# Kernel optimization log

Hardware: AMD Instinct MI355X
Metric: run time of the kernel (lower is better)

The kernel has to match this reference:

```python
import math
import jax, jax.numpy as jnp
from jax import lax
import numpy as np

D_MODEL = 1024
BATCH = 2
SEQ = 8192
DEPTH = 2

GRID_W = 64
CTX_LEN = 256
SSM_WIDTH = 3 * D_MODEL // 8
SSM_GROUP = 16
SSM_GROUPS = SSM_WIDTH // SSM_GROUP
SSM_STATE = 64
FNET_WIDTH = D_MODEL // 4
FNET_GROUPS = 4
FNET_GROUP = FNET_WIDTH // FNET_GROUPS
HEAD_DIM = 64
NA_WIDTH = 3 * D_MODEL // 8
NA_HEADS = NA_WIDTH // HEAD_DIM
IN_WIDTH = SSM_WIDTH + FNET_WIDTH + 3 * NA_WIDTH
NA_ROWS_MAX = 8
NA_COLS = 16
RPB_ROWS = 2 * NA_ROWS_MAX - 1
RPB_COLS = 2 * NA_COLS - 1
ROPE_BASE = 10000.0
D_FF = -(-8 * D_MODEL // (3 * 256)) * 256
EPS = 1e-6


def rmsnorm(x, g):
    x32 = x.astype(jnp.float32)
    y = x32 * lax.rsqrt(jnp.mean(x32 * x32, axis=-1, keepdims=True) + EPS)
    return (y * g.astype(jnp.float32)).astype(x.dtype)


def modulate(x, shift, scale):
    return x * (1 + scale) + shift


def axial_rope(x, row, col):
    half = HEAD_DIM // 2
    quarter = half // 2
    freqs = ROPE_BASE ** (-jnp.arange(quarter, dtype=jnp.float32) / quarter)

    def rot(xs, pos):
        ang = pos.astype(jnp.float32)[:, None] * freqs
        cos = jnp.cos(ang)[None, :, None, :]
        sin = jnp.sin(ang)[None, :, None, :]
        x1, x2 = xs[..., :quarter], xs[..., quarter:]
        return jnp.concatenate([x1 * cos - x2 * sin, x2 * cos + x1 * sin], axis=-1)

    x32 = x.astype(jnp.float32)
    return jnp.concatenate([rot(x32[..., :half], row), rot(x32[..., half:], col)], axis=-1).astype(x.dtype)


def ssm_discretise(a_re, a_im, log_dt, b_re, b_im):
    lam = lax.complex(a_re.astype(jnp.float32), a_im.astype(jnp.float32))
    dt = jnp.exp(log_dt.astype(jnp.float32))[:, None]
    lam_bar = jnp.exp(lam * dt)
    bmat = lax.complex(b_re.astype(jnp.float32), b_im.astype(jnp.float32))
    b_bar = ((lam_bar - 1) / lam)[..., None] * bmat
    return lam_bar, b_bar


def ssm_scan(lam_bar, bu, h0, reverse):
    if h0 is not None:
        edge = -1 if reverse else 0
        bu = bu.at[:, edge].add(lam_bar * h0)
    a = jnp.broadcast_to(lam_bar, bu.shape)

    def combine(e1, e2):
        a1, b1 = e1
        a2, b2 = e2
        return a1 * a2, a2 * b1 + b2

    _, h = lax.associative_scan(combine, (a, bu), axis=1, reverse=reverse)
    return h


def s5_mixer(u, uc, a_re, a_im, log_dt, b_re, b_im, c_re, c_im, d_skip, w_glu, need_ctx_out):
    B, L, _ = u.shape
    Lc = uc.shape[1]
    u32 = u.astype(jnp.float32)
    uc32 = uc.astype(jnp.float32)
    ug = u32.reshape(B, L, SSM_GROUPS, SSM_GROUP).astype(jnp.complex64)
    ucg = uc32.reshape(B, Lc, SSM_GROUPS, SSM_GROUP).astype(jnp.complex64)
    dsk = d_skip.astype(jnp.float32)
    y = u32 * dsk
    yc = uc32 * dsk if need_ctx_out else None
    for direction in range(2):
        rev = direction == 1
        lam_bar, b_bar = ssm_discretise(a_re[direction], a_im[direction], log_dt[direction],
                                        b_re[direction], b_im[direction])
        cmat = lax.complex(c_re[direction].astype(jnp.float32), c_im[direction].astype(jnp.float32))
        hc = ssm_scan(lam_bar, jnp.einsum('gph,blgh->blgp', b_bar, ucg), None, rev)
        h0 = hc[:, 0] if rev else hc[:, -1]
        h = ssm_scan(lam_bar, jnp.einsum('gph,blgh->blgp', b_bar, ug), h0, rev)
        y = y + jnp.einsum('ghp,blgp->blgh', cmat, h).real.reshape(B, L, SSM_WIDTH)
        if need_ctx_out:
            yc = yc + jnp.einsum('ghp,blgp->blgh', cmat, hc).real.reshape(B, Lc, SSM_WIDTH)

    def glu(z):
        z = jax.nn.gelu(z).astype(u.dtype)
        return z * jax.nn.sigmoid(z @ w_glu)

    return glu(y), (glu(yc) if need_ctx_out else None)


def fnet_mixer(f, w_fourier):
    B, L, _ = f.shape
    fg = f.astype(jnp.float32).reshape(B, L, FNET_GROUPS, FNET_GROUP)
    mixed = jnp.fft.fft2(fg, axes=(1, 3), norm="ortho").real.reshape(B, L, FNET_WIDTH)
    return mixed.astype(f.dtype) @ w_fourier


def na_latent(q, k, v, kc, vc, rpb):
    B, L, H, d = q.shape
    R = L // GRID_W
    wr = min(NA_ROWS_MAX, R)
    nwin = wr * NA_COLS
    qg = q.reshape(B, R, GRID_W, H, d)
    kg = k.reshape(B, R, GRID_W, H, d)
    vg = v.reshape(B, R, GRID_W, H, d)
    cols = jnp.arange(GRID_W)
    col_start = jnp.clip(cols - NA_COLS // 2, 0, GRID_W - NA_COLS)
    col_idx = col_start[:, None] + jnp.arange(NA_COLS)
    dc = col_idx - cols[:, None] + (NA_COLS - 1)
    scale = d ** -0.5

    def row_block(args):
        r, q_row = args
        rs = jnp.clip(r - wr // 2, 0, R - wr)
        k_rows = lax.dynamic_slice_in_dim(kg, rs, wr, axis=1)
        v_rows = lax.dynamic_slice_in_dim(vg, rs, wr, axis=1)
        k_win = k_rows[:, :, col_idx]
        v_win = v_rows[:, :, col_idx]
        dr = rs + jnp.arange(wr) - r + (NA_ROWS_MAX - 1)
        bias = rpb[:, dr[:, None, None], dc[None]]
        bias = jnp.transpose(bias, (0, 2, 1, 3)).astype(jnp.float32)
        s_win = jnp.einsum('bqhd,bwqkhd->bhqwk', q_row, k_win).astype(jnp.float32) * scale + bias[None]
        s_win = s_win.reshape(B, H, GRID_W, nwin)
        s_ctx = jnp.einsum('bqhd,bchd->bhqc', q_row, kc).astype(jnp.float32) * scale
        p = jax.nn.softmax(jnp.concatenate([s_win, s_ctx], axis=-1), axis=-1).astype(q.dtype)
        p_win = p[..., :nwin].reshape(B, H, GRID_W, wr, NA_COLS)
        p_ctx = p[..., nwin:]
        return (jnp.einsum('bhqwk,bwqkhd->bqhd', p_win, v_win)
                + jnp.einsum('bhqc,bchd->bqhd', p_ctx, vc))

    o = lax.map(row_block, (jnp.arange(R), jnp.moveaxis(qg, 1, 0)))
    return jnp.moveaxis(o, 0, 1).reshape(B, L, H * d)


def na_context(qc, kc, vc):
    B, Lc, H, d = qc.shape
    s = jnp.einsum('bqhd,bkhd->bhqk', qc, kc).astype(jnp.float32) * d ** -0.5
    p = jax.nn.softmax(s, axis=-1).astype(qc.dtype)
    return jnp.einsum('bhqk,bkhd->bqhd', p, vc).reshape(B, Lc, H * d)


def swiglu(h, w_gate, w_up, w_down):
    return (jax.nn.silu(h @ w_gate) * (h @ w_up)) @ w_down


def trunk_layer(x, xc, c, c_ctx, row, col, w_mod, b_mod, g_pre_mix, g_post_mix, w_in,
                ssm_a_re, ssm_a_im, ssm_log_dt, ssm_b_re, ssm_b_im, ssm_c_re, ssm_c_im, ssm_d, w_glu,
                w_fourier, na_rpb, w_out, g_pre_ffn, g_post_ffn, w_ffn_gate, w_ffn_up, w_ffn_down, last):
    B, L, _ = x.shape
    Lc = xc.shape[1]
    mod = (jax.nn.silu(c) @ w_mod + b_mod)[:, None, :]
    mod_c = jax.nn.silu(c_ctx) @ w_mod + b_mod
    sh1, sc1, g1, sh2, sc2, g2 = jnp.split(mod, 6, axis=-1)
    sh1c, sc1c, g1c, sh2c, sc2c, g2c = jnp.split(mod_c, 6, axis=-1)

    h = modulate(rmsnorm(x, g_pre_mix), sh1, sc1) @ w_in
    hc = modulate(rmsnorm(xc, g_pre_mix), sh1c, sc1c) @ w_in
    splits = list(np.cumsum([SSM_WIDTH, FNET_WIDTH, NA_WIDTH, NA_WIDTH]))
    u, f, q, k, v = jnp.split(h, splits, axis=-1)
    uc, fc, qc, kc, vc = jnp.split(hc, splits, axis=-1)

    y_ssm, yc_ssm = s5_mixer(u, uc, ssm_a_re, ssm_a_im, ssm_log_dt, ssm_b_re, ssm_b_im,
                             ssm_c_re, ssm_c_im, ssm_d, w_glu, not last)
    y_fft = fnet_mixer(f, w_fourier)
    q = axial_rope(q.reshape(B, L, NA_HEADS, HEAD_DIM), row, col)
    k = axial_rope(k.reshape(B, L, NA_HEADS, HEAD_DIM), row, col)
    v = v.reshape(B, L, NA_HEADS, HEAD_DIM)
    kc = kc.reshape(B, Lc, NA_HEADS, HEAD_DIM)
    vc = vc.reshape(B, Lc, NA_HEADS, HEAD_DIM)
    y_na = na_latent(q, k, v, kc, vc, na_rpb)
    o = jnp.concatenate([y_ssm, y_fft, y_na], axis=-1) @ w_out
    x = x + g1 * rmsnorm(o, g_post_mix)
    if not last:
        y_fft_c = fnet_mixer(fc, w_fourier)
        y_na_c = na_context(qc.reshape(B, Lc, NA_HEADS, HEAD_DIM), kc, vc)
        oc = jnp.concatenate([yc_ssm, y_fft_c, y_na_c], axis=-1) @ w_out
        xc = xc + g1c * rmsnorm(oc, g_post_mix)

    x = x + g2 * rmsnorm(swiglu(modulate(rmsnorm(x, g_pre_ffn), sh2, sc2), w_ffn_gate, w_ffn_up, w_ffn_down), g_post_ffn)
    if not last:
        xc = xc + g2c * rmsnorm(swiglu(modulate(rmsnorm(xc, g_pre_ffn), sh2c, sc2c), w_ffn_gate, w_ffn_up, w_ffn_down), g_post_ffn)
    else:
        xc = None
    return x, xc


def setup_inputs(seed: int = 0) -> dict:
    key = jax.random.key(seed)
    ks = jax.random.split(key, 26)
    f32 = jnp.float32

    def nrm(k, shape, scale):
        return jax.random.normal(k, shape, f32) * scale

    G, P, Hc = SSM_GROUPS, SSM_STATE, SSM_GROUP
    n_idx = jnp.arange(P, dtype=f32)
    return {
        "x": nrm(ks[0], (BATCH, SEQ, D_MODEL), 1.0),
        "c": nrm(ks[1], (BATCH, D_MODEL), 1.0),
        "ctx": nrm(ks[2], (BATCH, CTX_LEN, D_MODEL), 1.0),
        "c_ctx": nrm(ks[3], (D_MODEL,), 1.0),
        "w_mod": nrm(ks[4], (DEPTH, D_MODEL, 6 * D_MODEL), D_MODEL ** -0.5),
        "b_mod": nrm(ks[5], (DEPTH, 6 * D_MODEL), 0.01),
        "g_pre_mix": 1.0 + nrm(ks[6], (DEPTH, D_MODEL), 0.1),
        "g_post_mix": 1.0 + nrm(ks[7], (DEPTH, D_MODEL), 0.1),
        "w_in": nrm(ks[8], (DEPTH, D_MODEL, IN_WIDTH), D_MODEL ** -0.5),
        "ssm_a_re": -0.5 + nrm(ks[9], (DEPTH, 2, G, P), 0.01),
        "ssm_a_im": math.pi * n_idx + nrm(ks[10], (DEPTH, 2, G, P), 0.01),
        "ssm_log_dt": jax.random.uniform(ks[11], (DEPTH, 2, G), f32, math.log(1e-3), math.log(1e-1)),
        "ssm_b_re": nrm(ks[12], (DEPTH, 2, G, P, Hc), (2 * Hc) ** -0.5),
        "ssm_b_im": nrm(ks[13], (DEPTH, 2, G, P, Hc), (2 * Hc) ** -0.5),
        "ssm_c_re": nrm(ks[14], (DEPTH, 2, G, Hc, P), (2 * P) ** -0.5),
        "ssm_c_im": nrm(ks[15], (DEPTH, 2, G, Hc, P), (2 * P) ** -0.5),
        "ssm_d": nrm(ks[16], (DEPTH, SSM_WIDTH), 1.0),
        "w_glu": nrm(ks[17], (DEPTH, SSM_WIDTH, SSM_WIDTH), SSM_WIDTH ** -0.5),
        "w_fourier": nrm(ks[18], (DEPTH, FNET_WIDTH, FNET_WIDTH), FNET_WIDTH ** -0.5),
        "na_rpb": nrm(ks[19], (DEPTH, NA_HEADS, RPB_ROWS, RPB_COLS), 0.02),
        "w_out": nrm(ks[20], (DEPTH, D_MODEL, D_MODEL), D_MODEL ** -0.5),
        "g_pre_ffn": 1.0 + nrm(ks[21], (DEPTH, D_MODEL), 0.1),
        "g_post_ffn": 1.0 + nrm(ks[22], (DEPTH, D_MODEL), 0.1),
        "w_ffn_gate": nrm(ks[23], (DEPTH, D_MODEL, D_FF), D_MODEL ** -0.5),
        "w_ffn_up": nrm(ks[24], (DEPTH, D_MODEL, D_FF), D_MODEL ** -0.5),
        "w_ffn_down": nrm(ks[25], (DEPTH, D_FF, D_MODEL), D_FF ** -0.5),
    }


def reference(x, c, ctx, c_ctx, w_mod, b_mod, g_pre_mix, g_post_mix, w_in,
              ssm_a_re, ssm_a_im, ssm_log_dt, ssm_b_re, ssm_b_im, ssm_c_re, ssm_c_im, ssm_d, w_glu,
              w_fourier, na_rpb, w_out, g_pre_ffn, g_post_ffn, w_ffn_gate, w_ffn_up, w_ffn_down):
    L = x.shape[1]
    t = jnp.arange(L)
    row = t // GRID_W
    col = t % GRID_W
# ... rest of the reference not shown
```

## Files before the change

kernel.hip:

```cpp
#include <hip/hip_runtime.h>
#include <hip/hip_bf16.h>
#include <hip/hip_cooperative_groups.h>
#include <cstdio>
#include <cstdint>
namespace cg = cooperative_groups;

#ifndef MK_MULTI
#define MK_MULTI 0
#endif

typedef __attribute__((ext_vector_type(8))) short bf16x8;
typedef __attribute__((ext_vector_type(4))) float f32x4;
typedef __attribute__((ext_vector_type(16))) float f32x16;
typedef unsigned short u16;
typedef __attribute__((ext_vector_type(4))) unsigned u32x4;

#define DEV __device__ __forceinline__


constexpr int DM = 1024, SEQ = 8192, LCX = 256;
constexpr int NLAT = 2 * SEQ, NCTX = 2 * LCX, MR = NLAT + NCTX;
constexpr int INW = 1792, DFF = 2816;
constexpr int TCH = 32, NCH = MR / TCH;
constexpr int NPH = 22;
// ... 374 lines not shown
              a[e + 8] = x2 * cs + x1 * sn;
            }
          }
          const float sc = isq ? 0.125f : 1.f;
          u16* base = (isq ? P.qbuf() : P.kbuf()) + (size_t)m * 384 + off;
#pragma unroll
          for (int q = 0; q < 4; ++q)
            store_bf4(base + 8 * q + 4 * hi, a[4 * q] * sc, a[4 * q + 1] * sc, a[4 * q + 2] * sc, a[4 * q + 3] * sc);
        } else {
#pragma unroll
          for (int r = 0; r < 16; ++r) {
            int feat = nt - 1408 + (r & 3) + 8 * (r >> 2) + 4 * hi;
            if (m < NLAT)
              P.vT()[((size_t)((m >> 13) * 384 + feat)) * SEQ + (m & (SEQ - 1))] = f2bf(a[r]);
            else
              P.vTc()[((size_t)(((m - NLAT) >> 8) * 384 + feat)) * LCX + ((m - NLAT) & 255)] = f2bf(a[r]);
          }
        }
      }
    }
  }
};

struct EpiSsmEnd {
  float* Eg;
  template <int NI, int NJ>
  DEV void operator()(f32x16 (&acc)[NI][NJ], int nW, int mW, int lane) const {
    for_quads(acc, nW, mW, lane, [&](int nf, int m, float a, float b, float c, float d) {
      if (m < NCH) *(float4*)(Eg + (size_t)m * 256 + nf) = make_float4(a, b, c, d);
    });
  }
};

DEV float gelu_tanh(float x) {
  float u = 0.7978845608028654f * (x + 0.044715f * x * x * x);
  float t = 1.f - 2.f / (1.f + __expf(2.f * u));
  return 0.5f * x * (1.f + t);
}

struct EpiSsmOut {
  u16* zb;
  int g;
  template <int NI, int NJ>
  DEV void operator()(f32x16 (&acc)[NI][NJ], int nW, int mW, int lane) const {
    for_quads(acc, nW, mW, lane, [&](int nf, int m, float a, float b, float c, float d) {
      if (m < NCH) {
        int t = nf >> 4, h = nf & 15;
        store_bf4(zb + ((size_t)g * MR + m * TCH + t) * 16 + h, gelu_tanh(a), gelu_tanh(b), gelu_tanh(c),
                  gelu_tanh(d));
      }
    });
  }
};

struct EpiGlu {
  const u16* zb;
  u16* yc;
  template <int NI, int NJ>
  DEV void operator()(f32x16 (&acc)[NI][NJ], int nW, int mW, int lane) const {
    for_quads(acc, nW, mW, lane, [&](int nf, int m, float a, float b, float c, float d) {
      uint2 zz = *(const uint2*)(zb + ((size_t)(nf >> 4) * MR + m) * 16 + (nf & 15));
      float z0 = bf2f((u16)(zz.x & 0xffff)), z1 = bf2f((u16)(zz.x >> 16));
      float z2 = bf2f((u16)(zz.y & 0xffff)), z3 = bf2f((u16)(zz.y >> 16));
      store_bf4(yc + (size_t)m * 1024 + nf, z0 / (1.f + __expf(-a)), z1 / (1.f + __expf(-b)), z2 / (1.f + __expf(-c)),
                z3 / (1.f + __expf(-d)));
    });
  }
};

struct EpiFnetA {
  u16* A1b;
  template <int NI, int NJ>
  DEV void operator()(f32x16 (&acc)[NI][NJ], int nW, int mW, int lane) const {
    for_quads(acc, nW, mW, lane, [&](int nf, int m, float a, float b, float c, float d) {
      int k1 = nf >> 1;
      int cc = m >> 8, j = m & 255;
      u16* p = A1b + ((size_t)(k1 * 128 + cc * 2)) * 256 + j;
      p[0] = f2bf(a);
      p[256] = f2bf(b);
      p[128 * 256] = f2bf(c);
      p[128 * 256 + 256] = f2bf(d);
    });
  }
};

struct EpiFnetCtx {
  u16* Gb;
  template <int NI, int NJ>
  DEV void operator()(f32x16 (&acc)[NI][NJ], int nW, int mW, int lane) const {
    for_quads(acc, nW, mW, lane, [&](int nf, int m, float a, float b, float c, float d) {
      int k = nf >> 1;
      const float s = 1.f / 128.f;
      u16* p = Gb + (size_t)k * 512 + m;
      p[0] = f2bf(a * s);
      p[256] = f2bf(b * s);
      p[512] = f2bf(c * s);
      p[512 + 256] = f2bf(d * s);
    });
  }
};

struct EpiFnetC {
  u16* Gb;
  template <int NI, int NJ>
  DEV void operator()(f32x16 (&acc)[NI][NJ], int nW, int mW, int lane) const {
    for_quads(acc, nW, mW, lane, [&](int nf, int m, float a, float b, float c, float d) {
      int k2 = nf >> 1;
      const float s = 0.0013810679320049757f;
      u16* p = Gb + (size_t)k2 * 128 * 512 + m;
      p[0] = f2bf(a * s);
      p[256] = f2bf(b * s);
      p[128 * 512] = f2bf(c * s);
      p[128 * 512 + 256] = f2bf(d * s);
    });
  }
};

struct EpiStoreBf {
  u16* dst;
  int ld, coff;
  template <int NI, int NJ>
  DEV void operator()(f32x16 (&acc)[NI][NJ], int nW, int mW, int lane) const {
    for_quads(acc, nW, mW, lane, [&](int nf, int m, float a, float b, float c, float d) {
      store_bf4(dst + (size_t)m * ld + coff + nf, a, b, c, d);
    });
  }
};

struct EpiGateUp {
  u16* hid;
  template <int NI, int NJ>
  DEV void operator()(f32x16 (&acc)[NI][NJ], int nW, int mW, int lane) const {
    const int hi = lane >> 5;
#pragma unroll
    for (int ip = 0; ip < NI / 2; ++ip)
#pragma unroll
      for (int j = 0; j < NJ; ++j) {
        const int m = mW + j * 32 + (lane & 31);
#pragma unroll
        for (int q = 0; q < 4; ++q) {
          float o[4];
#pragma unroll
          for (int e = 0; e < 4; ++e) {
            float g = acc[2 * ip][j][4 * q + e], u = acc[2 * ip + 1][j][4 * q + e];
            o[e] = g / (1.f + __expf(-g)) * u;
          }
          int col = (nW >> 6) * 32 + ip * 32 + 8 * q + 4 * hi;
          store_bf4(hid + (size_t)m * DFF + col, o[0], o[1], o[2], o[3]);
        }
      }
  }
};

DEV void transpose_tile(const float* src, int K, int N, u16* dst, int mode, int kt, int nt, char* smem) {
  float* s = (float*)smem;
  const int tid = g_tid();
  const int k0 = kt * 64, n0 = nt * 64;
#pragma unroll
  for (int i = 0; i < 4; ++i) {
    int id = tid + 256 * i;
    int kk = id >> 4, c4 = id & 15;
    float4 v = *(const float4*)(src + (size_t)(k0 + kk) * N + n0 + c4 * 4);
    s[kk * 65 + c4 * 4 + 0] = v.x;
    s[kk * 65 + c4 * 4 + 1] = v.y;
    s[kk * 65 + c4 * 4 + 2] = v.z;
    s[kk * 65 + c4 * 4 + 3] = v.w;
  }
  __syncthreads();
#pragma unroll
  for (int i = 0; i < 2; ++i) {
    int id = tid + 256 * i;
    int nn = id >> 3, kc = id & 7;
    int n = n0 + nn;
    int row = mode == 0 ? n : (64 * (n >> 5) + (n & 31) + (mode == 2 ? 32 : 0));
    uint4 o;
    o.x = pack2(s[(kc * 8 + 0) * 65 + nn], s[(kc * 8 + 1) * 65 + nn]);
    o.y = pack2(s[(kc * 8 + 2) * 65 + nn], s[(kc * 8 + 3) * 65 + nn]);
    o.z = pack2(s[(kc * 8 + 4) * 65 + nn], s[(kc * 8 + 5) * 65 + nn]);
    o.w = pack2(s[(kc * 8 + 6) * 65 + nn], s[(kc * 8 + 7) * 65 + nn]);
    *(uint4*)(dst + (size_t)row * K + k0 + kc * 8) = o;
  }
  __syncthreads();
}

DEV void lam_pow(float are, float aim, float dt, int n, float& pr, float& pi) {
  float mag = expf((float)n * are * dt);
  double rev = (double)n * (double)aim * (double)dt * 0.15915494309189535;
  rev -= rint(rev);
  float fr = (float)rev;
  pr = mag * hw_cos_rev(fr);
  pi = mag * hw_sin_rev(fr);
}
DEV void zoh_factor(float are, float aim, float dt, float& fr, float& fi) {
  float lr, li;
  lam_pow(are, aim, dt, 1, lr, li);
  float nr = lr - 1.f, ni = li;
  float d2 = are * are + aim * aim;
  fr = (nr * are + ni * aim) / d2;
  fi = (ni * are - nr * aim) / d2;
}

constexpr int PREP_TR = 2852;
constexpr int PREP_KF = 24 * 63;
constexpr int PREP_WC = 24 * 2 * 32;
constexpr int PREP_WE = 24 * 2 * 8;
constexpr int PREP_MW = 64;
constexpr int PREP_N = PREP_TR + PREP_KF + PREP_WC + PREP_WE + PREP_MW;
constexpr int EXPAND_N = 24 * 32;

DEV void prep_job(const Params& P, int layer, int job, char* smem) {
  const int tid = g_tid();
  if (job < PREP_TR) {
    int j = job;
    if (j < 448) { transpose_tile(P.w_in + (size_t)layer * DM * INW, DM, INW, P.wt_in(), 0, j / 28, j % 28, smem); return; }
    j -= 448;
    if (j < 256) { transpose_tile(P.w_out + (size_t)layer * DM * DM, DM, DM, P.wt_out(), 0, j / 16, j % 16, smem); return; }
    j -= 256;
    if (j < 36) { transpose_tile(P.w_glu + (size_t)layer * 384 * 384, 384, 384, P.wt_glu(), 0, j / 6, j % 6, smem); return; }
    j -= 36;
    if (j < 704) { transpose_tile(P.w_gate + (size_t)layer * DM * DFF, DM, DFF, P.wt_gu(), 1, j / 44, j % 44, smem); return; }
    j -= 704;
    if (j < 704) { transpose_tile(P.w_up + (size_t)layer * DM * DFF, DM, DFF, P.wt_gu(), 2, j / 44, j % 44, smem); return; }
    j -= 704;
    transpose_tile(P.w_down + (size_t)layer * DFF * DM, DFF, DM, P.wt_dn(), 0, j / 16, j % 16, smem);
    return;
  }
  job -= PREP_TR;
  float* sf = (float*)smem;
  if (job < PREP_KF) {
    const int g = job / 63, delta = job % 63 - 31;
    const int ad = delta < 0 ? -delta : delta;
    float* sQ = sf;
    float* sCQ = sf + 256;
    float* sB = sf + 256 + 4096;
#pragma unroll
    for (int i = 0; i < 4; ++i) {
      const float* src = ((i & 1) ? P.b_im : P.b_re) + ((size_t)(((layer * 2 + (i >> 1)) * 24 + g) * 64)) * 16;
      *(float4*)(sB + i * 1024 + tid * 4) = *(const float4*)(src + tid * 4);
    }
    if (tid < 128) {
      int dir = tid >> 6, p = tid & 63;
      int ix = ((layer * 2 + dir) * 24 + g) * 64 + p;
      float are = P.a_re[ix], aim = P.a_im[ix], dt = expf(P.log_dt[(layer * 2 + dir) * 24 + g]);
      float pr, pi, fr, fi;
      lam_pow(are, aim, dt, ad, pr, pi);
      zoh_factor(are, aim, dt, fr, fi);
      sQ[(dir * 64 + p) * 2 + 0] = pr * fr - pi * fi;
      sQ[(dir * 64 + p) * 2 + 1] = pr * fi + pi * fr;
    }
    __syncthreads();
#pragma unroll
    for (int i = 0; i < 8; ++i) {
      int e = tid + 256 * i;
      int dir = e >> 10, h = (e >> 6) & 15, p = e & 63;
      size_t ci = ((size_t)(((layer * 2 + dir) * 24 + g) * 16 + h)) * 64 + p;
      float cr = P.c_re[ci], cim = P.c_im[ci];
      float qr = sQ[(dir * 64 + p) * 2], qi = sQ[(dir * 64 + p) * 2 + 1];
      sCQ[e * 2 + 0] = cr * qr - cim * qi;
      sCQ[e * 2 + 1] = cr * qi + cim * qr;
    }
    __syncthreads();
    const int h = tid >> 4, hp = tid & 15;
    float val = 0.f;
#pragma unroll
    for (int dir = 0; dir < 2; ++dir) {
      bool need = dir == 0 ? (delta >= 0) : (delta <= 0);
      if (need) {
        const float* br = sB + (dir * 2) * 1024 + hp;
        const float* bi = sB + (dir * 2 + 1) * 1024 + hp;
        const float* cq = sCQ + ((dir * 16 + h) * 64) * 2;
#pragma unroll 16
        for (int p = 0; p < 64; ++p) val += cq[p * 2] * br[p * 16] - cq[p * 2 + 1] * bi[p * 16];
      }
    }
    if (delta == 0 && h == hp) val += P.ssm_d[layer * 384 + g * 16 + h];
    P.Ktau()[(size_t)job * 256 + tid] = val;
    __syncthreads();
    return;
  }
  job -= PREP_KF;
  if (job < PREP_WC) {
    const int j = job & 31, dir = (job >> 5) & 1, g = job >> 6;
    float* sP = sf;
    if (tid < 64) {
      int p = tid;
      int ix = ((layer * 2 + dir) * 24 + g) * 64 + p;
      float are = P.a_re[ix], aim = P.a_im[ix], dt = expf(P.log_dt[(layer * 2 + dir) * 24 + g]);
      float pr, pi;
      lam_pow(are, aim, dt, dir == 0 ? j + 1 : 32 - j, pr, pi);
      sP[p * 2] = pr;
      sP[p * 2 + 1] = pi;
      if (j == 0) {
        float tr, ti;
        lam_pow(are, aim, dt, 32, tr, ti);
        P.lamT()[((dir * 24 + g) * 64 + p) * 2] = tr;
        P.lamT()[((dir * 24 + g) * 64 + p) * 2 + 1] = ti;
      }
    }
    __syncthreads();
#pragma unroll
    for (int i = 0; i < 8; ++i) {
      int e = tid + 256 * i;
      int h = e >> 7, pc = e & 127, p = pc >> 1, ri = pc & 1;
      size_t ci = ((size_t)(((layer * 2 + dir) * 24 + g) * 16 + h)) * 64 + p;
      float cr = P.c_re[ci], cim = P.c_im[ci];
      float pr = sP[p * 2], pi = sP[p * 2 + 1];
      float v = ri == 0 ? (cr * pr - cim * pi) : -(cr * pi + cim * pr);
      P.A_out()[((size_t)(g * 512 + j * 16 + h)) * 768 + 512 + dir * 128 + pc] = f2bf(v);
    }
    __syncthreads();
    return;
  }
  job -= PREP_WC;
  if (job < PREP_WE) {
    const int jq = job & 7, dir = (job >> 3) & 1, g = job >> 4;
    float* sP = sf;
    {
      int jj = tid >> 6, p = tid & 63;
      int j = jq * 4 + jj;
      int ix = ((layer * 2 + dir) * 24 + g) * 64 + p;
      float are = P.a_re[ix], aim = P.a_im[ix], dt = expf(P.log_dt[(layer * 2 + dir) * 24 + g]);
      float pr, pi, fr, fi;
      lam_pow(are, aim, dt, dir == 0 ? 31 - j : j, pr, pi);
      zoh_factor(are, aim, dt, fr, fi);
      sP[(jj * 64 + p) * 2] = pr * fr - pi * fi;
      sP[(jj * 64 + p) * 2 + 1] = pr * fi + pi * fr;
    }
    __syncthreads();
    {
      const int prow = tid >> 1, half = tid & 1, p = prow >> 1, ri = prow & 1;
      const size_t bbase = ((size_t)(((layer * 2 + dir) * 24 + g) * 64 + p)) * 16;
      u16* dst = P.A_end() + ((size_t)(g * 256 + dir * 128 + prow)) * 512 + jq * 64 + half * 32;
#pragma unroll
      for (int q = 0; q < 2; ++q) {
        int jj = half * 2 + q;
        float pr = sP[(jj * 64 + p) * 2], pi = sP[(jj * 64 + p) * 2 + 1];
        unsigned pk[8];
#pragma unroll
        for (int h2 = 0; h2 < 8; ++h2) {
          float b0r = P.b_re[bbase + 2 * h2], b0i = P.b_im[bbase + 2 * h2];
          float b1r = P.b_re[bbase + 2 * h2 + 1], b1i = P.b_im[bbase + 2 * h2 + 1];
          float v0 = ri == 0 ? (pr * b0r - pi * b0i) : (pr * b0i + pi * b0r);
          float v1 = ri == 0 ? (pr * b1r - pi * b1i) : (pr * b1i + pi * b1r);
          pk[h2] = pack2(v0, v1);
        }
        *(uint4*)(dst + q * 16) = make_uint4(pk[0], pk[1], pk[2], pk[3]);
        *(uint4*)(dst + q * 16 + 8) = make_uint4(pk[4], pk[5], pk[6], pk[7]);
      }
    }
    __syncthreads();
    return;
  }
  job -= PREP_WE;
  {
    const int nb = job & 7, g = (job >> 3) & 3, ri = job >> 5;
    const float* wf = P.w_fourier + (size_t)layer * 256 * 256;
    float* sW = sf;
    float* sT = sf + 2048;
#pragma unroll
    for (int i = 0; i < 2; ++i) {
      int e = tid + 256 * i;
      *(float4*)(sW + e * 4) = *(const float4*)(wf + (size_t)(g * 64 + (e >> 3)) * 256 + nb * 32 + (e & 7) * 4);
    }
    if (tid < 64) {
      float fr = (float)tid * (1.f / 64.f);
      sT[tid] = ri ? hw_sin_rev(fr) : hw_cos_rev(fr);
    }
    __syncthreads();
    const int nl = tid >> 3, jg = tid & 7;
    const int n = nb * 32 + nl;
    unsigned pk[4];
#pragma unroll
    for (int jp = 0; jp < 4; ++jp) {
      float sum2[2];
#pragma unroll
      for (int q = 0; q < 2; ++q) {
        int j = jg * 8 + jp * 2 + q;
        float sum = 0.f;
#pragma unroll 8
        for (int m = 0; m < 64; ++m) sum += sT[(m * j) & 63] * sW[m * 32 + nl];
        sum2[q] = sum;
      }
      pk[jp] = pack2(sum2[0], sum2[1]);
    }
    *(uint4*)(P.MWt() + (size_t)n * 512 + ri * 256 + g * 64 + jg * 8) = make_uint4(pk[0], pk[1], pk[2], pk[3]);
    __syncthreads();
  }
}

DEV void expand_job(const Params& P, int job) {
  const int tid = g_tid();
  const int g = job >> 5, t = job & 31;
  const int h = tid >> 4, cgp = tid & 15;
  u16* dst = P.A_out() + ((size_t)(g * 512 + t * 16 + h)) * 768 + cgp * 32;
#pragma unroll
  for (int q = 0; q < 2; ++q) {
    int sidx = cgp * 2 + q;
    int dI = t - sidx + 31;
    const float4* src = (const float4*)(P.Ktau() + ((size_t)(g * 63 + dI)) * 256 + h * 16);
    float4 a = src[0], b = src[1], c = src[2], d = src[3];
    *(uint4*)(dst + q * 16) = make_uint4(pack2(a.x, a.y), pack2(a.z, a.w), pack2(b.x, b.y), pack2(b.z, b.w));
    *(uint4*)(dst + q * 16 + 8) = make_uint4(pack2(c.x, c.y), pack2(c.z, c.w), pack2(d.x, d.y), pack2(d.z, d.w));
  }
}

constexpr int CONST_MOD = 384, CONST_D128 = 16, CONST_D256 = 64, CONST_T = 1024;
constexpr int CONST_N = CONST_MOD + CONST_D128 + CONST_D256 + CONST_T;

DEV void const_job(const Params& P, int job, char* smem) {
  const int tid = g_tid();
  if (job < CONST_MOD) {
    const int layer = job / 192, cb = job % 192;
    float* sv = (float*)smem;
    float* red = sv + 3 * 1024;
    for (int i = tid; i < 3 * 1024; i += 256) {
      int v = i >> 10, k = i & 1023;
      float cv = v < 2 ? P.c[v * 1024 + k] : P.c_ctx[k];
      sv[i] = cv / (1.f + __expf(-cv));
    }
    __syncthreads();
    const int kg = tid >> 5, cl = tid & 31;
    const int n = cb * 32 + cl;
    const float* W = P.w_mod + (size_t)layer * DM * 6144 + n;
    float a0 = 0.f, a1 = 0.f, a2 = 0.f;
#pragma unroll 16
    for (int k = kg * 128; k < kg * 128 + 128; ++k) {
      float wv = W[(size_t)k * 6144];
      a0 += sv[k] * wv;
      a1 += sv[1024 + k] * wv;
      a2 += sv[2048 + k] * wv;
    }
    red[(kg * 3 + 0) * 32 + cl] = a0;
    red[(kg * 3 + 1) * 32 + cl] = a1;
    red[(kg * 3 + 2) * 32 + cl] = a2;
    __syncthreads();
    if (tid < 96) {
      int v = tid >> 5, c2 = tid & 31;
      float s = P.b_mod[layer * 6144 + cb * 32 + c2];
      for (int q = 0; q < 8; ++q) s += red[(q * 3 + v) * 32 + c2];
      P.mod()[(layer * 3 + v) * 6144 + cb * 32 + c2] = s;
    }
    __syncthreads();
    return;
  }
  job -= CONST_MOD;
  if (job < CONST_D128) {
#pragma unroll
    for (int i = 0; i < 8; ++i) {
      int idx = job * 2048 + tid + 256 * i;
      int row = idx >> 7, r = idx & 127;
      int k1 = row >> 1, ri = row & 1;
      float fr = (float)((k1 * r) & 127) * (1.f / 128.f);
      P.D128()[idx] = f2bf(ri ? -hw_sin_rev(fr) : hw_cos_rev(fr));
    }
    return;
  }
  job -= CONST_D128;
  if (job < CONST_D256) {
#pragma unroll
    for (int i = 0; i < 8; ++i) {
      int idx = job * 2048 + tid + 256 * i;
      int row = idx >> 8, l = idx & 255;
      int k = row >> 1, ri = row & 1;
      float fr = (float)((k * l) & 255) * (1.f / 256.f);
      P.D256()[idx] = f2bf(ri ? -hw_sin_rev(fr) : hw_cos_rev(fr));
    }
    return;
  }
  job -= CONST_D256;
  {
#pragma unroll
    for (int i = 0; i < 8; ++i) {
      int idx = job * 2048 + tid + 256 * i;
      int k1 = idx >> 14, row = (idx >> 7) & 127, col = idx & 127;
      int k2 = row >> 1, ri = row & 1, cc = col >> 1, rj = col & 1;
      float fr = (float)((cc * (k1 + 128 * k2)) & 8191) * (1.f / 8192.f);
      float cs = hw_cos_rev(fr), sn = hw_sin_rev(fr);
      float v = (ri == rj) ? cs : (ri == 0 ? sn : -sn);
      P.Tmat()[idx] = f2bf(v);
    }
  }
}

DEV float4 ld4(const float* p) { return *(const float4*)p; }
DEV float4 ldbf4(const u16* p) {
  uint2 v = *(const uint2*)p;
  return make_float4(bf2f((u16)(v.x & 0xffff)), bf2f((u16)(v.x >> 16)), bf2f((u16)(v.y & 0xffff)), bf2f((u16)(v.y >> 16)));
}
DEV float sq4(float4 v) { return v.x * v.x + v.y * v.y + v.z * v.z + v.w * v.w; }

constexpr int NR = 4;
DEV void rowop(const Params& P, int kind, int layer, int m0, int lane) {
  const bool last = layer == 1;
  if (kind == 2 && last && m0 >= NLAT) return;
  const int mi = m0 < NLAT ? (m0 >> 13) : 2;
  float* resid = m0 < NLAT ? P.out + (size_t)m0 * DM : P.xctx() + (size_t)(m0 - NLAT) * DM;
  const float* xin;
  if (kind == 0 || (kind == 1 && layer == 0))
    xin = m0 < NLAT ? P.x + (size_t)m0 * DM : P.ctx + (size_t)(m0 - NLAT) * DM;
  else
    xin = resid;
  const float* modv = P.mod() + (size_t)(layer * 3 + mi) * 6144;
  float4 v[NR][4];
#pragma unroll
  for (int r = 0; r < NR; ++r)
#pragma unroll
    for (int i = 0; i < 4; ++i) v[r][i] = ld4(xin + (size_t)r * DM + i * 256 + lane * 4);
  if (kind != 0) {
    const float* gpost = (kind == 1 ? P.g_post_mix : P.g_post_ffn) + layer * DM;
    const float* gate = modv + (kind == 1 ? 2048 : 5120);
    float4 o[NR][4];
    float ss[NR];
#pragma unroll
    for (int r = 0; r < NR; ++r) {
      ss[r] = 0.f;
#pragma unroll
      for (int i = 0; i < 4; ++i) {
        o[r][i] = ldbf4(P.obuf() + (size_t)(m0 + r) * DM + i * 256 + lane * 4);
        ss[r] += sq4(o[r][i]);
      }
    }
    float rinv[NR];
#pragma unroll
    for (int r = 0; r < NR; ++r) rinv[r] = rsqrtf(wave_sum(ss[r]) * (1.f / DM) + EPS);
#pragma unroll
    for (int i = 0; i < 4; ++i) {
      float4 gp = ld4(gpost + i * 256 + lane * 4), gt = ld4(gate + i * 256 + lane * 4);
#pragma unroll
      for (int r = 0; r < NR; ++r) {
        v[r][i].x += gt.x * (o[r][i].x * rinv[r] * gp.x);
        v[r][i].y += gt.y * (o[r][i].y * rinv[r] * gp.y);
        v[r][i].z += gt.z * (o[r][i].z * rinv[r] * gp.z);
        v[r][i].w += gt.w * (o[r][i].w * rinv[r] * gp.w);
      }
    }
    float* dst = (kind == 2 && last) ? P.out + (size_t)m0 * DM : resid;
#pragma unroll
    for (int r = 0; r < NR; ++r)
#pragma unroll
      for (int i = 0; i < 4; ++i) *(float4*)(dst + (size_t)r * DM + i * 256 + lane * 4) = v[r][i];
    if (kind == 2 && last) return;
  }
  const int la = kind == 2 ? layer + 1 : layer;
  const float* gpre = (kind == 1 ? P.g_pre_ffn : P.g_pre_mix) + la * DM;
  const float* mv = P.mod() + (size_t)(la * 3 + mi) * 6144;
  const float* sh = mv + (kind == 1 ? 3072 : 0);
  const float* sc = mv + (kind == 1 ? 4096 : 1024);
  float rinv2[NR];
#pragma unroll
  for (int r = 0; r < NR; ++r) {
    float ss = 0.f;
#pragma unroll
    for (int i = 0; i < 4; ++i) ss += sq4(v[r][i]);
    rinv2[r] = rsqrtf(wave_sum(ss) * (1.f / DM) + EPS);
  }
#pragma unroll
  for (int i = 0; i < 4; ++i) {
    int col = i * 256 + lane * 4;
    float4 gp = ld4(gpre + col), s1 = ld4(sc + col), s0 = ld4(sh + col);
#pragma unroll
    for (int r = 0; r < NR; ++r)
      store_bf4(P.abuf() + (size_t)(m0 + r) * DM + col, v[r][i].x * rinv2[r] * gp.x * (1.f + s1.x) + s0.x,
                v[r][i].y * rinv2[r] * gp.y * (1.f + s1.y) + s0.y, v[r][i].z * rinv2[r] * gp.z * (1.f + s1.z) + s0.z,
                v[r][i].w * rinv2[r] * gp.w * (1.f + s1.w) + s0.w);
  }
}

DEV void attn_wave(const Params& P, int layer, bool isctx, int b, int h, int r, int cgp, int lane) {
  const int qi = lane & 15, g = lane >> 4;
  int mq, c = 0, cs = 0, cb = 0, rs = 0;
  if (!isctx) {
    c = cgp * 16 + qi;
    mq = b * SEQ + r * 64 + c;
    cs = c - 8;
    cs = cs < 0 ? 0 : (cs > 48 ? 48 : cs);
    cb = cgp == 0 ? 0 : (cgp == 1 ? 8 : (cgp == 2 ? 24 : 32));
    rs = r - 4;
    rs = rs < 0 ? 0 : (rs > 120 ? 120 : rs);
// ... 215 lines not shown
#pragma unroll
      for (int i = 0; i < 4; ++i) {
        p[t * 4 + i] = __expf(s[t][i] - mnew);
        psum += p[t * 4 + i];
      }
    lrun = lrun * alpha + psum;
    bf16x8 pf;
#pragma unroll
    for (int e = 0; e < 8; ++e) pf[e] = (short)f2bf(p[e]);
#pragma unroll
    for (int d = 0; d < 4; ++d) o[d] *= alpha;
    pvmma(o[0], x.v0a, x.v0b, pf);
    pvmma(o[1], x.v1a, x.v1b, pf);
    pvmma(o[2], x.v2a, x.v2b, pf);
    pvmma(o[3], x.v3a, x.v3b, pf);
  };
  auto step = [&](const KV& x, int idx) {
    if (idx < nwin) {
      const int kr = rsA + idx;
      if (kr < rsA + 8) update(x, oA, mA, lA, qA0, qA1, kr - r + 7);
      if (kr >= rsB) update(x, oB, mB, lB, qB0, qB1, kr - (r + 1) + 7);
    } else {
      update(x, oA, mA, lA, qA0, qA1, -1);
      update(x, oB, mB, lB, qB0, qB1, -1);
    }
  };
  KV ka, kb2;
  loadkv(ka, 0);
  for (int idx = 0; idx < nb; idx += 2) {
    loadkv(kb2, idx + 1);
    step(ka, idx);
    loadkv(ka, idx + 2);
    if (idx + 1 < nb) step(kb2, idx + 1);
  }
  {
    float l = lA + __shfl_xor(lA, 16);
    l += __shfl_xor(l, 32);
    const float inv = 1.f / l;
#pragma unroll
    for (int d = 0; d < 4; ++d)
      store_bf4(P.ycat() + (size_t)mqA * DM + 640 + h * 64 + d * 16 + g * 4, oA[d][0] * inv, oA[d][1] * inv,
                oA[d][2] * inv, oA[d][3] * inv);
  }
  {
    float l = lB + __shfl_xor(lB, 16);
    l += __shfl_xor(l, 32);
    const float inv = 1.f / l;
#pragma unroll
    for (int d = 0; d < 4; ++d)
      store_bf4(P.ycat() + (size_t)mqB * DM + 640 + h * 64 + d * 16 + g * 4, oB[d][0] * inv, oB[d][1] * inv,
                oB[d][2] * inv, oB[d][3] * inv);
  }
}

DEV void carry_wave(const Params& P, int wjob, int lane) {
  const int pg = wjob & 7;
  int combo = wjob >> 3;
  const int g = combo % 24;
  combo /= 24;
  const int dir = combo & 1, b = combo >> 1;
  const int p = pg * 8 + (lane & 7), seg = lane >> 3;
  const float lr = P.lamT()[((dir * 24 + g) * 64 + p) * 2], li = P.lamT()[((dir * 24 + g) * 64 + p) * 2 + 1];
  auto chunk_of = [&](int n) {
    if (n < 8) return 512 + b * 8 + (dir ? 7 - n : n);
    int c = n - 8;
    return b * 256 + (dir ? 255 - c : c);
  };
  float cr = 0.f, ci = 0.f;
#pragma unroll 1
  for (int bt = 0; bt < 3; ++bt) {
    float2 e[11];
#pragma unroll
    for (int i = 0; i < 11; ++i) {
      size_t row = (size_t)(g * NCH + chunk_of(seg * 33 + bt * 11 + i));
      e[i] = *(const float2*)(P.E() + row * 256 + dir * 128 + p * 2);
    }
#pragma unroll
    for (int i = 0; i < 11; ++i) {
      float nr = lr * cr - li * ci + e[i].x, ni = lr * ci + li * cr + e[i].y;
      cr = nr;
      ci = ni;
    }
  }
  float sr = lr, si = li;
#pragma unroll
  for (int k = 0; k < 5; ++k) {
    float t = sr * sr - si * si;
    si = 2.f * sr * si;
    sr = t;
  }
  const float l33r = sr * lr - si * li, l33i = sr * li + si * lr;
  float stR = 0.f, stI = 0.f;
#pragma unroll
  for (int k = 1; k < 8; ++k) {
    int src = (lane - 8) & 63;
    float pr_ = __shfl(stR, src), pi_ = __shfl(stI, src), er = __shfl(cr, src), ei = __shfl(ci, src);
    if (seg == k) {
      stR = l33r * pr_ - l33i * pi_ + er;
      stI = l33r * pi_ + l33i * pr_ + ei;
    }
  }
  cr = stR;
  ci = stI;
#pragma unroll 1
  for (int bt = 0; bt < 3; ++bt) {
    float2 e[11];
#pragma unroll
    for (int i = 0; i < 11; ++i) {
      size_t row = (size_t)(g * NCH + chunk_of(seg * 33 + bt * 11 + i));
      e[i] = *(const float2*)(P.E() + row * 256 + dir * 128 + p * 2);
    }
#pragma unroll
    for (int i = 0; i < 11; ++i) {
      size_t row = (size_t)(g * NCH + chunk_of(seg * 33 + bt * 11 + i));
      *(unsigned*)(P.UB() + row * 768 + 512 + dir * 128 + p * 2) = pack2(cr, ci);
      float nr = lr * cr - li * ci + e[i].x, ni = lr * ci + li * cr + e[i].y;
      cr = nr;
      ci = ni;
    }
  }
}

DEV void run_phase(const Params& P, int ph, int bid, int nblk, char* smem, const XcdMap& xm) {
  const int lane = g_tid() & 63, w = g_tid() >> 6;
  if (ph == 0) {
    for (int job = bid; job < CONST_N + PREP_N; job += nblk) {
      if (job < CONST_N) const_job(P, job, smem);
      else prep_job(P, 0, job - CONST_N, smem);
    }
    return;
  }
  if (ph == 1) {
    for (int job = bid; job < MR / 16 + EXPAND_N; job += nblk) {
      if (job < MR / 16) rowop(P, 0, 0, (job * 4 + w) * NR, lane);
      else expand_job(P, job - MR / 16);
    }
    return;
  }
  const int layer = (ph - 2) / 10, sub = (ph - 2) % 10;
  switch (sub) {
    case 0: {
      EpiInproj epi{P};
      big_gemm_phase<2>(P.wt_in(), DM, P.abuf(), DM, DM, 7, 7, bid, nblk, smem, epi, xm);
      if (layer == 1)
        for (int job = bid; job < EXPAND_N; job += nblk) expand_job(P, job);
    } break;
    case 1: {
      const int J0 = 768, J1 = J0 + 48, J2 = J1 + 240, J3 = J2 + 512, J4 = J3 + 16;
      for (int job = bid; job < J4; job += nblk) {
        if (job < J0) {
          int rp2 = job & 63, bh = job >> 6;
          attn_wave2(P, layer, bh / 6, bh % 6, rp2 * 2, w, lane);
        } else if (job < J1) {
          int j = job - J0;
          int qb = j & 3, bh = j >> 2;
          attn_wave(P, layer, true, bh / 6, bh % 6, 0, qb * 4 + w, lane);
        } else if (job < J2) {
          int j = job - J1;
          int g = j / 10, t = j % 10;
          EpiSsmEnd epi{P.E() + (size_t)g * NCH * 256};
          gemm_tile<0>(P.A_end() + (size_t)g * 256 * 512, 512, P.UB() + (size_t)g * NCH * 768, 768, 512, (t & 1) * 128,
                           (t >> 1) * 128, NCH, smem, epi);
        } else if (job < J3) {
          int j = job - J2;
          int b = j >> 8, t = j & 255;
          EpiFnetA epi{P.A1() + (size_t)b * 128 * 128 * 256};
          gemm_tile<1>(P.D128(), 128, P.fbuf() + (size_t)b * SEQ * 256, 64 * 256, 128, (t & 1) * 128, (t >> 1) * 128,
                          64 * 256, smem, epi);
        } else {
          int j = job - J3;
          int b = j >> 3, t = j & 7;
          EpiFnetCtx epi{P.Gbuf() + (size_t)(NLAT + b * LCX) * 512};
          gemm_tile<1>(P.D256(), 256, P.fbuf() + (size_t)(NLAT + b * LCX) * 256, 256, 256, (t & 3) * 128, (t >> 2) * 128,
                          256, smem, epi);
        }
      }
    } break;
    case 2: {
      for (int job = bid; job < 192; job += nblk) carry_wave(P, job * 4 + w, lane);
    } break;
    case 3: {
      for (int job = bid; job < 480 + 512; job += nblk) {
        if (job < 480) {
          int g = job / 20, t = job % 20;
          EpiSsmOut epi{P.zbuf(), g};
          gemm_tile<0>(P.A_out() + (size_t)g * 512 * 768, 768, P.UB() + (size_t)g * NCH * 768, 768, 768, (t & 3) * 128,
                       (t >> 2) * 128, NCH, smem, epi);
        } else {
          int j = job - 480;
          int bk = j >> 1, t = j & 1;
          int k1 = bk & 127, b = bk >> 7;
          EpiFnetC epi{P.Gbuf() + (size_t)(b * SEQ + k1) * 512};
          gemm_tile<1>(P.Tmat() + (size_t)k1 * 128 * 128, 128, P.A1() + (size_t)bk * 128 * 256, 256, 128, 0, t * 128, 256,
                       smem, epi);
        }
      }
    } break;
    case 4: {
      for (int job = bid; job < 396 + 264; job += nblk) {
        if (job < 396) {
          EpiGlu epi{P.zbuf(), P.ycat()};
          gemm_tile<2>(P.wt_glu(), 384, P.zbuf(), 384, 384, (job % 3) * 128, (job / 3) * 128, MR, smem, epi);
        } else {
          int j = job - 396;
          EpiStoreBf epi{P.ycat(), DM, 384};
          gemm_tile<0>(P.MWt(), 512, P.Gbuf(), 512, 512, (j & 1) * 128, (j >> 1) * 128, MR, smem, epi);
        }
      }
    } break;
    case 5: {
      EpiStoreBf epi{P.obuf(), DM, 0};
      big_gemm_phase<3>(P.wt_out(), DM, P.ycat(), DM, DM, 4, 4, bid, nblk, smem, epi, xm);
    } break;
    case 6: {
      for (int job = bid; job < MR / 16; job += nblk) rowop(P, 1, layer, (job * 4 + w) * NR, lane);
    } break;
    case 7: {
      EpiGateUp epi{P.hidden()};
      big_gemm_phase<3>(P.wt_gu(), DM, P.abuf(), DM, DM, 22, 2, bid, nblk, smem, epi, xm);
    } break;
    case 8: {
      EpiStoreBf epi{P.obuf(), DM, 0};
      big_gemm_phase<3>(P.wt_dn(), DFF, P.hidden(), DFF, DFF, 4, 4, bid, nblk, smem, epi, xm);
    } break;
    case 9: {
      const int nrow = MR / 16;
      const int total = nrow + (layer == 0 ? PREP_N : 0);
      for (int job = bid; job < total; job += nblk) {
        if (job < nrow) rowop(P, 2, layer, (job * 4 + w) * NR, lane);
        else prep_job(P, 1, job - nrow, smem);
      }
    } break;
  }
}

#if MK_MULTI
__global__ void __launch_bounds__(256, 2) phase_kernel(Params P, int ph) {
  __shared__ __attribute__((aligned(16))) char smem[65536];
  XcdMap xm{0, 0, 0, 0};
  run_phase(P, ph, blockIdx.x, gridDim.x, smem, xm);
}
#else
#define XB_XCNT(j) (64 * (j))
#define XB_XSUB(j) (1024 + 64 * (j))
#define XB_XGEN(j) (2048 + 64 * (j))
#define XB_TOP 3072
#define XB_TOPGEN 3136
#define XB_WORDS 3200
DEV unsigned xb_ld(unsigned* p) { return __hip_atomic_load(p, __ATOMIC_RELAXED, __HIP_MEMORY_SCOPE_AGENT); }
DEV unsigned xb_add(unsigned* p, unsigned v) { return __hip_atomic_fetch_add(p, v, __ATOMIC_RELAXED, __HIP_MEMORY_SCOPE_AGENT); }

DEV void grid_barrier(unsigned* bar, unsigned k, unsigned xcc, unsigned nloc, unsigned nx) {
  asm volatile("s_waitcnt vmcnt(0)" ::: "memory");
  __syncthreads();
  if (threadIdx.x == 0) {
    const unsigned old = xb_add(&bar[XB_XSUB(xcc)], 1u);
    if (old + 1u == k * nloc) {
      __builtin_amdgcn_fence(__ATOMIC_RELEASE, "agent");
      asm volatile("s_waitcnt vmcnt(0)" ::: "memory");
      const unsigned og = xb_add(&bar[XB_TOP], 1u);
      if (og + 1u == k * nx) xb_add(&bar[XB_TOPGEN], 1u);
      else
        while (xb_ld(&bar[XB_TOPGEN]) < k) __builtin_amdgcn_s_sleep(4);
      __builtin_amdgcn_fence(__ATOMIC_ACQUIRE, "agent");
      xb_add(&bar[XB_XGEN(xcc)], 1u);
      asm volatile("s_waitcnt vmcnt(0)" ::: "memory");
    } else {
      while (xb_ld(&bar[XB_XGEN(xcc)]) < k) __builtin_amdgcn_s_sleep(8);
      __builtin_amdgcn_fence(__ATOMIC_ACQUIRE, "agent");
      asm volatile("s_waitcnt vmcnt(0)" ::: "memory");
    }
  }
  __syncthreads();
}

__global__ void __launch_bounds__(256) fwd_megakernel(Params P, unsigned* bar) {
  __shared__ __attribute__((aligned(16))) char smem[65536];
  cg::grid_group grid = cg::this_grid();
  const unsigned xcc = (unsigned)__builtin_amdgcn_s_getreg((3 << 11) | 20) & 0xFu;
  unsigned* s_rank = (unsigned*)smem;
  if (threadIdx.x == 0) *s_rank = xb_add(&bar[XB_XCNT(xcc)], 1u);
  __threadfence();
  grid.sync();
  const unsigned rank = __builtin_amdgcn_readfirstlane(*s_rank);
  __syncthreads();
  unsigned nloc = 0, nx = 0, ord = 0;
#pragma unroll
  for (unsigned j = 0; j < 16; ++j) {
    const unsigned c = xb_ld(&bar[XB_XCNT(j)]);
    nx += c > 0u ? 1u : 0u;
    ord += (c > 0u && j < xcc) ? 1u : 0u;
    nloc = j == xcc ? c : nloc;
  }
  nloc = __builtin_amdgcn_readfirstlane(nloc);
  nx = __builtin_amdgcn_readfirstlane(nx);
  ord = __builtin_amdgcn_readfirstlane(ord);
  const XcdMap xm{(int)ord, (int)nx, (int)rank, (int)nloc};
  unsigned round = 0;
  for (int ph = 0; ph < NPH; ++ph) {
    int bid = blockIdx.x;
    asm volatile("" : "+s"(bid));
    run_phase(P, ph, bid, gridDim.x, smem, xm);
#ifdef PROBE_DUP
    {
      const int sub = ph < 2 ? 10 + ph : (ph - 2) % 10;
      if ((PROBE_DUP >> sub) & 1) {
        grid_barrier(bar, ++round, xcc, nloc, nx);
        asm volatile("" : "+s"(bid));
        run_phase(P, ph, bid, gridDim.x, smem, xm);
      }
    }
#endif
    if (ph + 1 < NPH) grid_barrier(bar, ++round, xcc, nloc, nx);
  }
}
#endif

extern "C" void kernel_launch(void* const* d_in, const int* in_sizes, int n_in, void* d_out, int out_size, void* d_ws,
                              size_t ws_size, hipStream_t stream) {
  Params p{};
  const float* const* in = (const float* const*)d_in;
  p.x = in[0]; p.c = in[1]; p.ctx = in[2]; p.c_ctx = in[3]; p.w_mod = in[4]; p.b_mod = in[5];
// ... 30 lines not shown
```

Before: 2.382 ms.

## Batch two transpose tiles per job and skip dead context work in last layer

Each weight-transpose prep job now handles two 64x64 tiles, with all global loads issued before the shared-memory writes, which halves the transpose job count and raises memory-level parallelism. The modulation matvec unroll goes from 16 to 32. In the last layer, context-stream attention and context FNet jobs are skipped, since the context stream's output is unused after the final layer. The skip depends on the context result in layer 1 truly being dead, and the doubled tile needs twice the shared memory.

```diff
diff --git a/kernel.hip b/kernel.hip
--- a/kernel.hip
+++ b/kernel.hip
@@ -550,33 +550,50 @@
   }
 };
 
-DEV void transpose_tile(const float* src, int K, int N, u16* dst, int mode, int kt, int nt, char* smem) {
+DEV void transpose_tile(const float* src, int K, int N, u16* dst, int mode, int t0, int NTN, char* smem) {
   float* s = (float*)smem;
   const int tid = g_tid();
-  const int k0 = kt * 64, n0 = nt * 64;
-#pragma unroll
-  for (int i = 0; i < 4; ++i) {
-    int id = tid + 256 * i;
-    int kk = id >> 4, c4 = id & 15;
-    float4 v = *(const float4*)(src + (size_t)(k0 + kk) * N + n0 + c4 * 4);
-    s[kk * 65 + c4 * 4 + 0] = v.x;
-    s[kk * 65 + c4 * 4 + 1] = v.y;
-    s[kk * 65 + c4 * 4 + 2] = v.z;
-    s[kk * 65 + c4 * 4 + 3] = v.w;
-  }
+  float4 v[2][4];
+#pragma unroll
+  for (int h = 0; h < 2; ++h) {
+    const int k0 = ((t0 + h) / NTN) * 64, n0 = ((t0 + h) % NTN) * 64;
+#pragma unroll
+    for (int i = 0; i < 4; ++i) {
+      int id = tid + 256 * i;
+      int kk = id >> 4, c4 = id & 15;
+      v[h][i] = *(const float4*)(src + (size_t)(k0 + kk) * N + n0 + c4 * 4);
+    }
+  }
+#pragma unroll
+  for (int h = 0; h < 2; ++h)
+#pragma unroll
+    for (int i = 0; i < 4; ++i) {
+      int id = tid + 256 * i;
+      int kk = id >> 4, c4 = id & 15;
+      float* d = s + h * 4160 + kk * 65 + c4 * 4;
+      d[0] = v[h][i].x;
+      d[1] = v[h][i].y;
+      d[2] = v[h][i].z;
+      d[3] = v[h][i].w;
+    }
   __syncthreads();
 #pragma unroll
-  for (int i = 0; i < 2; ++i) {
-    int id = tid + 256 * i;
-    int nn = id >> 3, kc = id & 7;
-    int n = n0 + nn;
-    int row = mode == 0 ? n : (64 * (n >> 5) + (n & 31) + (mode == 2 ? 32 : 0));
-    uint4 o;
-    o.x = pack2(s[(kc * 8 + 0) * 65 + nn], s[(kc * 8 + 1) * 65 + nn]);
-    o.y = pack2(s[(kc * 8 + 2) * 65 + nn], s[(kc * 8 + 3) * 65 + nn]);
-    o.z = pack2(s[(kc * 8 + 4) * 65 + nn], s[(kc * 8 + 5) * 65 + nn]);
-    o.w = pack2(s[(kc * 8 + 6) * 65 + nn], s[(kc * 8 + 7) * 65 + nn]);
-    *(uint4*)(dst + (size_t)row * K + k0 + kc * 8) = o;
+  for (int h = 0; h < 2; ++h) {
+    const int k0 = ((t0 + h) / NTN) * 64, n0 = ((t0 + h) % NTN) * 64;
+    const float* sh = s + h * 4160;
+#pragma unroll
+    for (int i = 0; i < 2; ++i) {
+      int id = tid + 256 * i;
+      int nn = id >> 3, kc = id & 7;
+      int n = n0 + nn;
+      int row = mode == 0 ? n : (64 * (n >> 5) + (n & 31) + (mode == 2 ? 32 : 0));
+      uint4 o;
+      o.x = pack2(sh[(kc * 8 + 0) * 65 + nn], sh[(kc * 8 + 1) * 65 + nn]);
+      o.y = pack2(sh[(kc * 8 + 2) * 65 + nn], sh[(kc * 8 + 3) * 65 + nn]);
+      o.z = pack2(sh[(kc * 8 + 4) * 65 + nn], sh[(kc * 8 + 5) * 65 + nn]);
+      o.w = pack2(sh[(kc * 8 + 6) * 65 + nn], sh[(kc * 8 + 7) * 65 + nn]);
+      *(uint4*)(dst + (size_t)row * K + k0 + kc * 8) = o;
+    }
   }
   __syncthreads();
 }
@@ -598,7 +615,7 @@
   fi = (ni * are - nr * aim) / d2;
 }
 
-constexpr int PREP_TR = 2852;
+constexpr int PREP_TR = 1426;
 constexpr int PREP_KF = 24 * 63;
 constexpr int PREP_WC = 24 * 2 * 32;
 constexpr int PREP_WE = 24 * 2 * 8;
@@ -609,18 +626,18 @@
 DEV void prep_job(const Params& P, int layer, int job, char* smem) {
   const int tid = g_tid();
   if (job < PREP_TR) {
-    int j = job;
-    if (j < 448) { transpose_tile(P.w_in + (size_t)layer * DM * INW, DM, INW, P.wt_in(), 0, j / 28, j % 28, smem); return; }
+    int j = job * 2;
+    if (j < 448) { transpose_tile(P.w_in + (size_t)layer * DM * INW, DM, INW, P.wt_in(), 0, j, 28, smem); return; }
     j -= 448;
-    if (j < 256) { transpose_tile(P.w_out + (size_t)layer * DM * DM, DM, DM, P.wt_out(), 0, j / 16, j % 16, smem); return; }
+    if (j < 256) { transpose_tile(P.w_out + (size_t)layer * DM * DM, DM, DM, P.wt_out(), 0, j, 16, smem); return; }
     j -= 256;
-    if (j < 36) { transpose_tile(P.w_glu + (size_t)layer * 384 * 384, 384, 384, P.wt_glu(), 0, j / 6, j % 6, smem); return; }
+    if (j < 36) { transpose_tile(P.w_glu + (size_t)layer * 384 * 384, 384, 384, P.wt_glu(), 0, j, 6, smem); return; }
     j -= 36;
-    if (j < 704) { transpose_tile(P.w_gate + (size_t)layer * DM * DFF, DM, DFF, P.wt_gu(), 1, j / 44, j % 44, smem); return; }
+    if (j < 704) { transpose_tile(P.w_gate + (size_t)layer * DM * DFF, DM, DFF, P.wt_gu(), 1, j, 44, smem); return; }
     j -= 704;
-    if (j < 704) { transpose_tile(P.w_up + (size_t)layer * DM * DFF, DM, DFF, P.wt_gu(), 2, j / 44, j % 44, smem); return; }
+    if (j < 704) { transpose_tile(P.w_up + (size_t)layer * DM * DFF, DM, DFF, P.wt_gu(), 2, j, 44, smem); return; }
     j -= 704;
-    transpose_tile(P.w_down + (size_t)layer * DFF * DM, DFF, DM, P.wt_dn(), 0, j / 16, j % 16, smem);
+    transpose_tile(P.w_down + (size_t)layer * DFF * DM, DFF, DM, P.wt_dn(), 0, j, 16, smem);
     return;
   }
   job -= PREP_TR;
@@ -821,7 +838,7 @@
     const int n = cb * 32 + cl;
     const float* W = P.w_mod + (size_t)layer * DM * 6144 + n;
     float a0 = 0.f, a1 = 0.f, a2 = 0.f;
-#pragma unroll 16
+#pragma unroll 32
     for (int k = kg * 128; k < kg * 128 + 128; ++k) {
       float wv = W[(size_t)k * 6144];
       a0 += sv[k] * wv;
@@ -1343,6 +1360,7 @@
           int rp2 = job & 63, bh = job >> 6;
           attn_wave2(P, layer, bh / 6, bh % 6, rp2 * 2, w, lane);
         } else if (job < J1) {
+          if (layer == 1) continue;
           int j = job - J0;
           int qb = j & 3, bh = j >> 2;
           attn_wave(P, layer, true, bh / 6, bh % 6, 0, qb * 4 + w, lane);
@@ -1359,6 +1377,7 @@
           gemm_tile<1>(P.D128(), 128, P.fbuf() + (size_t)b * SEQ * 256, 64 * 256, 128, (t & 1) * 128, (t >> 1) * 128,
                           64 * 256, smem, epi);
         } else {
+          if (layer == 1) continue;
           int j = job - J3;
           int b = j >> 3, t = j & 7;
           EpiFnetCtx epi{P.Gbuf() + (size_t)(NLAT + b * LCX) * 512};
```

New measurement: 2.367 ms. Within noise of the previous version (-0.6%).
